# Kernel optimization log

Measured on AMD Instinct MI355X. Metric: run time of the kernel, lower is better.

Reference implementation:

```python
import math
import jax
import jax.numpy as jnp
from jax import lax

D_MODEL = 1024
BATCH = 8
SEQ = 4096
DEPTH = 4

CTX_LEN = 256
GRID_W = 64
NORM_EPS = 1e-6

HYENA_WIDTH = D_MODEL // 2
HYENA_ORDER = 2
HYENA_PROJ = (HYENA_ORDER + 1) * HYENA_WIDTH
SHORT_CONV = 3
FILTER_EMB = 33
FILTER_HIDDEN = 64
FILTER_FAST_DECAY = 0.3
FILTER_SLOW_DECAY = 1.5
FILTER_TARGET = 1e-2

DIFF_HEADS = 4
DIFF_HEAD_DIM = 64
DIFF_V_DIM = 2 * DIFF_HEAD_DIM
DIFF_QK_WIDTH = DIFF_HEADS * 2 * DIFF_HEAD_DIM
DIFF_WIDTH = DIFF_HEADS * DIFF_V_DIM
ROPE_BASE = 10000.0
ATTN_BLOCK = 128

IN_WIDTH = HYENA_PROJ + 2 * DIFF_QK_WIDTH + DIFF_WIDTH
MIX_WIDTH = HYENA_WIDTH + DIFF_WIDTH

POOL_WINDOWS = (2, 4, 8, 16)
POOL_GROUP = D_MODEL // len(POOL_WINDOWS)

N_EXPERTS = 16
EXPERT_FF = 2 * D_MODEL
EC_CAPACITY = 2


def rms_norm(x, g):
    xf = x.astype(jnp.float32)
    y = xf * lax.rsqrt(jnp.mean(xf * xf, axis=-1, keepdims=True) + NORM_EPS)
    return (y * g.astype(jnp.float32)).astype(x.dtype)


def rope_1d(x, pos):
    nf = x.shape[-1] // 2
    inv = ROPE_BASE ** (-jnp.arange(nf, dtype=jnp.float32) / nf)
    ang = pos.astype(jnp.float32)[:, None] * inv[None, :]
    shape = (1, ang.shape[0]) + (1,) * (x.ndim - 3) + (nf,)
    cos = jnp.cos(ang).reshape(shape).astype(x.dtype)
    sin = jnp.sin(ang).reshape(shape).astype(x.dtype)
    x1, x2 = x[..., :nf], x[..., nf:]
    return jnp.concatenate([x1 * cos - x2 * sin, x1 * sin + x2 * cos], axis=-1)


def axial_rope(x, row, col):
    half = x.shape[-1] // 2
    return jnp.concatenate([rope_1d(x[..., :half], row), rope_1d(x[..., half:], col)], axis=-1)


def short_conv_centred(u, w, b):
    L = u.shape[1]
    r = SHORT_CONV // 2
    up = jnp.pad(u, ((0, 0), (r, r), (0, 0)))
    return sum(up[:, j:j + L] * w[j] for j in range(SHORT_CONV)) + b


def hyena_filters(L, w1, b1, w2, b2, w3, b3, freq, wout):
    f32 = jnp.float32
    t = jnp.linspace(0.0, 1.0, L, dtype=f32)[:, None]
    bands = (FILTER_EMB - 1) // 2
    w = 2.0 * math.pi * jnp.arange(L, dtype=f32)[:, None] / L
    f = jnp.linspace(1e-4, bands - 1, bands, dtype=f32)[None, :]
    z = jnp.concatenate([t, jnp.cos(f * w), -jnp.sin(f * w)], axis=-1)
    fr = freq.astype(f32)
    h = jnp.sin(fr * (z @ w1.astype(f32) + b1.astype(f32)))
    h = jnp.sin(fr * (h @ w2.astype(f32) + b2.astype(f32)))
    h = jnp.sin(fr * (h @ w3.astype(f32) + b3.astype(f32)))
    h = h @ wout.astype(f32)
    max_decay = math.log(FILTER_TARGET) / FILTER_FAST_DECAY
    min_decay = math.log(FILTER_TARGET) / FILTER_SLOW_DECAY
    deltas = jnp.abs(jnp.linspace(min_decay, max_decay, HYENA_WIDTH, dtype=f32))
    decay = jnp.exp(-t * deltas[None, :])
    return h.reshape(L, HYENA_ORDER, 2, HYENA_WIDTH) * decay[:, None, None, :]


def long_conv_bidir(u, h_fwd, h_bwd, bias):
    L = u.shape[1]
    n = 2 * L
    uf = u.astype(jnp.float32)
    hf = jnp.fft.rfft(h_fwd, n=n, axis=0)
    hb = jnp.fft.rfft(h_bwd, n=n, axis=0)
    y_f = jnp.fft.irfft(jnp.fft.rfft(uf, n=n, axis=1) * hf, n=n, axis=1)[:, :L]
    y_b = jnp.fft.irfft(jnp.fft.rfft(uf[:, ::-1], n=n, axis=1) * hb, n=n, axis=1)[:, :L][:, ::-1]
    return (y_f + y_b + uf * bias.astype(jnp.float32)).astype(u.dtype)


def hyena_operator(p, conv_w, conv_b, filt, bias):
    uc = short_conv_centred(p, conv_w, conv_b)
    *gates, z = jnp.split(uc, HYENA_ORDER + 1, axis=-1)
    for o, gate in enumerate(gates):
        z = gate * long_conv_bidir(z, filt[:, o, 0], filt[:, o, 1], bias[o])
    return z


def qk_heads(p):
    return p.reshape(p.shape[:2] + (DIFF_HEADS, 2, DIFF_HEAD_DIM))


def v_heads(p):
    return p.reshape(p.shape[:2] + (DIFF_HEADS, DIFF_V_DIM))


def diff_attend(q, k, v, lam):
    s = jnp.einsum('bqhmd,bkhmd->bhmqk', q, k).astype(jnp.float32) * (DIFF_HEAD_DIM ** -0.5)
    p = jax.nn.softmax(s, axis=-1)
    a = p[:, :, 0] - lam * p[:, :, 1]
    return jnp.einsum('bhqk,bkhe->bqhe', a.astype(v.dtype), v)


def latent_diff_attention(q, k_lat, v_lat, k_ctx, v_ctx, lam):
    B, S = q.shape[:2]
    k_all = jnp.concatenate([k_ctx, k_lat], axis=1)
    v_all = jnp.concatenate([v_ctx, v_lat], axis=1)
    nblk = S // ATTN_BLOCK
    qb = jnp.moveaxis(q.reshape((B, nblk, ATTN_BLOCK) + q.shape[2:]), 1, 0)
    o = lax.map(lambda qi: diff_attend(qi, k_all, v_all, lam), qb)
    return jnp.moveaxis(o, 0, 1).reshape((B, S) + o.shape[3:])


def diff_out(o, subln_g, lam_init):
    return (rms_norm(o, subln_g) * (1.0 - lam_init)).reshape(o.shape[:2] + (DIFF_WIDTH,))


def hybrid_mixer(a, ac, ctx_full, lam_init, row, col, w_in, w_out, conv_w, conv_b,
                 filt_params, hy_bias, q_g, k_g, lam_vec, subln_g):
    lv = lam_vec.astype(jnp.float32)
    lam = jnp.exp(jnp.sum(lv[0] * lv[1])) - jnp.exp(jnp.sum(lv[2] * lv[3])) + lam_init
    S = a.shape[1]
    q_off = HYENA_PROJ
    kv_off = HYENA_PROJ + DIFF_QK_WIDTH
    v_off = kv_off + DIFF_QK_WIDTH
    p = a @ w_in
    hy = hyena_operator(p[..., :HYENA_PROJ], conv_w, conv_b, hyena_filters(S, *filt_params), hy_bias)
    q = axial_rope(rms_norm(qk_heads(p[..., q_off:kv_off]), q_g), row, col)
    k = axial_rope(rms_norm(qk_heads(p[..., kv_off:v_off]), k_g), row, col)
    v = v_heads(p[..., v_off:])
    pc = ac @ (w_in if ctx_full else w_in[:, kv_off:])
    pc_kv = pc[..., kv_off:] if ctx_full else pc
    kc = rms_norm(qk_heads(pc_kv[..., :DIFF_QK_WIDTH]), k_g)
    vc = v_heads(pc_kv[..., DIFF_QK_WIDTH:])
    o = latent_diff_attention(q, k, v, kc, vc, lam)
    y = jnp.concatenate([hy, diff_out(o, subln_g, lam_init)], axis=-1) @ w_out
    if not ctx_full:
        return y, None
    Lc = ac.shape[1]
    hyc = hyena_operator(pc[..., :HYENA_PROJ], conv_w, conv_b, hyena_filters(Lc, *filt_params), hy_bias)
    qc = rms_norm(qk_heads(pc[..., q_off:kv_off]), q_g)
    oc = diff_attend(qc, kc, vc, lam)
    yc = jnp.concatenate([hyc, diff_out(oc, subln_g, lam_init)], axis=-1) @ w_out
    return y, yc


def multiscale_pool(h, pool_w, pool_scale):
    B, L, D = h.shape
    hf = h.astype(jnp.float32)
    cs = jnp.concatenate([jnp.zeros((B, 1, D), jnp.float32), jnp.cumsum(hf, axis=1)], axis=1)
    t = jnp.arange(L)
    groups = []
    for gi, w in enumerate(POOL_WINDOWS):
        lo = jnp.clip(t - w // 2, 0, L)
        hi = jnp.clip(t + w // 2, 0, L)
        sl = slice(gi * POOL_GROUP, (gi + 1) * POOL_GROUP)
        cg = cs[..., sl]
        cnt = (hi - lo).astype(jnp.float32)[None, :, None]
        mean = (jnp.take(cg, hi, axis=1) - jnp.take(cg, lo, axis=1)) / cnt
        groups.append(mean - hf[..., sl])
    p = jnp.stack(groups, axis=2).astype(h.dtype)
    y = jnp.einsum('blgc,gcd->blgd', p, pool_w).reshape(B, L, D)
    return y * pool_scale


def expert_choice_ffn(h, router_w, w_gate, w_up, w_down):
    B, n, D = h.shape
    cap = EC_CAPACITY * n // N_EXPERTS
    aff = jax.nn.softmax((h @ router_w).astype(jnp.float32), axis=-1)
    g, idx = lax.top_k(jnp.swapaxes(aff, 1, 2), cap)
    xs = jax.vmap(lambda hb, ib: hb[ib])(h, idx)
    a = jnp.einsum('becd,edf->becf', xs, w_gate)
    u = jnp.einsum('becd,edf->becf', xs, w_up)
    y = jnp.einsum('becf,efd->becd', jax.nn.silu(a) * u, w_down) * g[..., None].astype(h.dtype)
    return jax.vmap(lambda yb, ib: jnp.zeros((n, D), yb.dtype).at[ib.reshape(-1)].add(yb.reshape(-1, D)))(y, idx)


def setup_inputs(seed: int = 0) -> dict:
    key = jax.random.key(seed)
    ks = iter(jax.random.split(key, 32))

    def nrm(shape, scale):
        return jax.random.normal(next(ks), shape, jnp.float32) * scale

    D = D_MODEL
    n_even = (DEPTH + 1) // 2
    n_odd = DEPTH // 2
    return {
        'x': nrm((BATCH, SEQ, D), 1.0),
        'c': nrm((BATCH, D), 1.0),
        'ctx': nrm((BATCH, CTX_LEN, D), 1.0),
        'c_ctx': nrm((D,), 1.0),
        'ada_w': nrm((DEPTH, D, 6 * D), 0.5 * D ** -0.5),
        'ada_b': nrm((DEPTH, 6 * D), 0.02),
        'norm_mix_g': 1.0 + nrm((DEPTH, D), 0.02),
        'norm_ffn_g': 1.0 + nrm((DEPTH, D), 0.02),
        'w_in': nrm((n_even, D, IN_WIDTH), D ** -0.5),
        'w_out': nrm((n_even, MIX_WIDTH, D), MIX_WIDTH ** -0.5),
        'hy_conv_w': nrm((n_even, SHORT_CONV, HYENA_PROJ), SHORT_CONV ** -0.5),
        'hy_conv_b': nrm((n_even, HYENA_PROJ), 0.02),
        'hy_f_w1': nrm((n_even, FILTER_EMB, FILTER_HIDDEN), FILTER_EMB ** -0.5),
        'hy_f_b1': nrm((n_even, FILTER_HIDDEN), 0.02),
        'hy_f_w2': nrm((n_even, FILTER_HIDDEN, FILTER_HIDDEN), FILTER_HIDDEN ** -0.5),
        'hy_f_b2': nrm((n_even, FILTER_HIDDEN), 0.02),
        'hy_f_w3': nrm((n_even, FILTER_HIDDEN, FILTER_HIDDEN), FILTER_HIDDEN ** -0.5),
        'hy_f_b3': nrm((n_even, FILTER_HIDDEN), 0.02),
        'hy_f_freq': 1.0 + nrm((n_even, FILTER_HIDDEN), 0.02),
        'hy_f_wout': nrm((n_even, FILTER_HIDDEN, HYENA_ORDER * 2 * HYENA_WIDTH), 0.05 * FILTER_HIDDEN ** -0.5),
        'hy_bias': nrm((n_even, HYENA_ORDER, HYENA_WIDTH), 0.5),
        'q_norm_g': 1.0 + nrm((n_even, DIFF_HEAD_DIM), 0.02),
        'k_norm_g': 1.0 + nrm((n_even, DIFF_HEAD_DIM), 0.02),
        'diff_lambda': nrm((n_even, 4, DIFF_HEAD_DIM), 0.1),
        'subln_g': 1.0 + nrm((n_even, DIFF_V_DIM), 0.02),
        'pool_w': nrm((n_odd, len(POOL_WINDOWS), POOL_GROUP, POOL_GROUP), POOL_GROUP ** -0.5),
        'pool_scale': 1.0 + nrm((n_odd, D), 0.1),
        'router_w': nrm((DEPTH, D, N_EXPERTS), D ** -0.5),
        'exp_w_gate': nrm((DEPTH, N_EXPERTS, D, EXPERT_FF), D ** -0.5),
        'exp_w_up': nrm((DEPTH, N_EXPERTS, D, EXPERT_FF), D ** -0.5),
        'exp_w_down': nrm((DEPTH, N_EXPERTS, EXPERT_FF, D), EXPERT_FF ** -0.5),
    }


def reference(x, c, ctx, c_ctx, ada_w, ada_b, norm_mix_g, norm_ffn_g, w_in, w_out,
              hy_conv_w, hy_conv_b, hy_f_w1, hy_f_b1, hy_f_w2, hy_f_b2, hy_f_w3, hy_f_b3,
              hy_f_freq, hy_f_wout, hy_bias, q_norm_g, k_norm_g, diff_lambda, subln_g,
              pool_w, pool_scale, router_w, exp_w_gate, exp_w_up, exp_w_down):
    B, S, D = x.shape
    rows = S // GRID_W
    row = jnp.repeat(jnp.arange(rows, dtype=jnp.int32), GRID_W)
    col = jnp.tile(jnp.arange(GRID_W, dtype=jnp.int32), rows)
    last_attn = ((DEPTH - 1) // 2) * 2
    s_lat = jax.nn.silu(c)
    s_ctx = jax.nn.silu(c_ctx)
    h, hc = x, ctx
# ... rest of the reference not shown
```

## Files before the change

kernel.hip:

```cpp
#include <hip/hip_runtime.h>
#include <cstdio>
#include <cstdint>

#ifndef MK_ONE_LAUNCH
#define MK_ONE_LAUNCH 1
#endif

#define GAS __attribute__((address_space(1)))
#define LAS __attribute__((address_space(3)))
typedef unsigned short bf16_t;
typedef short bf16x8 __attribute__((ext_vector_type(8)));
typedef short s16x4 __attribute__((ext_vector_type(4)));
typedef float f32x4 __attribute__((ext_vector_type(4)));
typedef float f32x2 __attribute__((ext_vector_type(2)));
typedef float f32x8 __attribute__((ext_vector_type(8)));
typedef float f32x16 __attribute__((ext_vector_type(16)));
typedef unsigned u32x4 __attribute__((ext_vector_type(4)));
typedef unsigned u32x2 __attribute__((ext_vector_type(2)));

constexpr int NB = 8, SEQ = 4096, CTX = 256, RPB = SEQ + CTX, MT = NB * RPB, DM = 1024, DEPTH = 4;
constexpr int TPB = RPB / 256;
constexpr int HYW = 512, INW = 3072, NE = 16, FF = 2048, CAPL = 512, CAPC = 32, ME = NB * CAPL + NB * CAPC;
constexpr int NWAVES = 8, NTHR = 512;
constexpr float NORM_EPS = 1e-6f;
// ... 583 lines not shown
  const __attribute__((address_space(3))) char* K3 = (const __attribute__((address_space(3))) char*)K_lds;
  qkt(pA0, pA1, K3, qr, r32, hi, mc, negm); partialSM(pA0, pA1, negbound);
#define STEP_CT(t, KS, VS, PQ0, PQ1, PP0, PP1) do { if ((t) + 2 < NT) DMA_TILE((t) + 2); \
    SBAR(); qkt(PQ0, PQ1, K3 + (KS) * (int)SHM_K, qr, r32, hi, mc, negm); finishSM(PP0, PP1, negbound, l_reg, pa0, pa1, pa2, pa3); SBAR(); \
    pv_d0<(VS) * (int)SHM_V>(o, vb0, pa0, pa1, pa2, pa3); partialSM(PQ0, PQ1, negbound); \
    if ((t) + 2 < NT) WAITBAR(4); else WAITBAR(0); } while (0)
  int j = 1;
  for (; j + 3 < NT; j += 4) {
    STEP_CT(j, 1, 0, pB0, pB1, pA0, pA1); STEP_CT(j + 1, 2, 1, pA0, pA1, pB0, pB1); STEP_CT(j + 2, 3, 2, pB0, pB1, pA0, pA1); STEP_CT(j + 3, 0, 3, pA0, pA1, pB0, pB1);
  }
  STEP_CT(j, 1, 0, pB0, pB1, pA0, pA1); STEP_CT(j + 1, 2, 1, pA0, pA1, pB0, pB1);
#undef STEP_CT
  SBAR(); qkt(pB0, pB1, K3 + 3 * (int)SHM_K, qr, r32, hi, mc, negm);
  finishSM(pA0, pA1, negbound, l_reg, pa0, pa1, pa2, pa3); SBAR();
  pv_d0<2 * (int)SHM_V>(o, vb0, pa0, pa1, pa2, pa3); partialSM(pB0, pB1, negbound);
  finishSM(pB0, pB1, negbound, l_reg, pa0, pa1, pa2, pa3); SBAR();
  pv_d0<3 * (int)SHM_V>(o, vb0, pa0, pa1, pa2, pa3);
#undef DMA_TILE
#undef WAITBAR
#undef BOFF
  if (hi == 0) li_l[r32] = l_reg; asm volatile("s_waitcnt lgkmcnt(0)" ::: "memory");
  float rli[16];
#pragma unroll
  for (int r = 0; r < 16; ++r) rli[r] = __builtin_amdgcn_rcpf(li_l[crow(r, hi)]);
#pragma unroll
  for (int d0 = 0; d0 < 4; ++d0)
#pragma unroll
    for (int r = 0; r < 16; ++r) o[d0][r] *= rli[r];
  __syncthreads();
  float* X = (float*)lds + wq * 4096;
  if (mp == 1) {
#pragma unroll
    for (int d0 = 0; d0 < 4; ++d0)
#pragma unroll
      for (int r = 0; r < 16; ++r) X[(d0 * 16 + r) * 64 + lane] = o[d0][r]; }
  __syncthreads();
  if (mp == 0) {
    float ss[16];
#pragma unroll
    for (int r = 0; r < 16; ++r) ss[r] = 0.f;
#pragma unroll
    for (int d0 = 0; d0 < 4; ++d0)
#pragma unroll
      for (int r = 0; r < 16; ++r) { const float d = o[d0][r] - lam * X[(d0 * 16 + r) * 64 + lane]; o[d0][r] = d; ss[r] = fmaf(d, d, ss[r]); }
#pragma unroll
    for (int r = 0; r < 16; ++r) { float s = ss[r]; s += __shfl_xor(s, 1); s += __shfl_xor(s, 2); s += __shfl_xor(s, 4); s += __shfl_xor(s, 8); s += __shfl_xor(s, 16);
      ss[r] = outscale / sqrtf(s * (1.f / 128.f) + 1e-6f); }
    bf16_t* Ow = Ob + (long)(wq * QBLK) * 1024;
#pragma unroll
    for (int d0 = 0; d0 < 4; ++d0) { const float gcol = subg[d0 * 32 + r32];
#pragma unroll
      for (int r = 0; r < 16; ++r) { const unsigned w = cvtpk(o[d0][r] * ss[r] * gcol, 0.f); Ow[(long)crow(r, hi) * 1024 + d0 * 32 + r32] = (bf16_t)(w & 0xffffu); } }
  }
  __syncthreads();
}
#undef KSWZ
#undef SBAR
}

struct Params { const float* in[31]; float* out; unsigned char* ws; int ph_lo, ph_hi; };
enum { I_X = 0, I_C, I_CTX, I_CCTX, I_ADAW, I_ADAB, I_NMG, I_NFG, I_WIN, I_WOUT, I_CONVW, I_CONVB, I_FW1, I_FB1, I_FW2, I_FB2, I_FW3, I_FB3, I_FFREQ, I_FWOUT, I_HYBIAS,
       I_QG, I_KG, I_LAMBDA, I_SUBLN, I_POOLW, I_POOLS, I_ROUTER, I_WGATE, I_WUP, I_WDOWN };
typedef const float* cfptr_t;
typedef __attribute__((address_space(4))) const cfptr_t* katab_t;
struct Frame {
    char* lds; int tid, lane, wave, G, bid, gw, NGW;
    katab_t in; unsigned char* ws;
};
#define WSP(T, off) ((T*)(F.ws + (off)))
__device__ __forceinline__ bool moe_split(int G) { return G % 8 == 0 && G / 8 >= 16; }

constexpr int TR_LDS = 64 * 65 * 4;
__device__ __forceinline__ void tr_load(f32x4 (&v)[16], const float* W, int N, int k0, int n0, int lane) {
    const int kr = lane >> 4, nc = lane & 15;
#pragma unroll
    for (int i = 0; i < 16; ++i) v[i] = __builtin_nontemporal_load((const f32x4*)(W + (size_t)(k0 + 4 * i + kr) * N + n0 + 4 * nc));
}
__device__ __forceinline__ void tr_store(const f32x4 (&v)[16], bf16_t* WT, int ldt, int k0, int orow0, float* scr, int lane, int hi_off = 0) {
    const int kr = lane >> 4, nc = lane & 15;
#pragma unroll
    for (int i = 0; i < 16; ++i) { float* d = scr + (4 * i + kr) * 65 + 4 * nc; d[0] = v[i][0]; d[1] = v[i][1]; d[2] = v[i][2]; d[3] = v[i][3]; }
    LDS_WAIT(); asm volatile("" ::: "memory");
    const int nl = lane >> 3, kc = lane & 7;
#pragma unroll
    for (int j = 0; j < 8; ++j) { const int n = nl + 8 * j; const float* s = scr + (8 * kc) * 65 + n;
        u32x4 o; o.x = cvt_pk_bf16(s[0 * 65], s[1 * 65]); o.y = cvt_pk_bf16(s[2 * 65], s[3 * 65]); o.z = cvt_pk_bf16(s[4 * 65], s[5 * 65]); o.w = cvt_pk_bf16(s[6 * 65], s[7 * 65]);
        __builtin_nontemporal_store(o, (u32x4*)(WT + (size_t)(orow0 + n + (j >= 4 ? hi_off : 0)) * ldt + k0 + 8 * kc)); }
    LDS_WAIT(); asm volatile("" ::: "memory");
}
__device__ __forceinline__ void transpose_item(const float* W, int N, bf16_t* WT, int ldt, int k0, int n0, int orow0, float* scr, int lane, int hi_off = 0) {
    f32x4 v[16]; tr_load(v, W, N, k0, n0, lane); tr_store(v, WT, ldt, k0, orow0, scr, lane, hi_off);
}
__device__ __forceinline__ void cvt_matrix(Frame& F, const float* W, int K, int N, bf16_t* WT, int ldt, int orow_base) {
    float* scr = (float*)(F.lds + F.wave * TR_LDS);
    const int nblk = N / 64, nitems = (K / 64) * nblk;
    for (int it = F.gw; it < nitems; it += F.NGW) { const int kb = it / nblk, nb = it % nblk; transpose_item(W, N, WT, ldt, kb * 64, nb * 64, orow_base + nb * 64, scr, F.lane); }
}

__device__ __forceinline__ void norm_mod_store(const f32x4 (&v)[4], float rstd, const float* g, const float* sc, const float* sh, bf16_t* orow, int lane) {
#pragma unroll
    for (int j = 0; j < 4; ++j) { const int col = 4 * lane + 256 * j;
        const f32x4 gg = *(const f32x4*)(g + col), s1 = *(const f32x4*)(sc + col), s0 = *(const f32x4*)(sh + col);
        f32x4 y = v[j] * rstd * gg * (s1 + 1.f) + s0;
        u32x2 w; w.x = cvt_pk_bf16(y[0], y[1]); w.y = cvt_pk_bf16(y[2], y[3]); st8(orow + col, w); }
}
__device__ __forceinline__ float row_rstd(const f32x4 (&v)[4]) {
    float s = 0.f;
// ... 353 lines not shown
            float xm = __shfl_up(x3, 1), xp = __shfl_down(x0, 1); if (F.lane == 0) xm = 0.f; if (F.lane == 63) xp = 0.f;
            const float y0 = w0 * xm + w1 * x0 + w2 * x1 + bs, y1 = w0 * x0 + w1 * x1 + w2 * x2 + bs, y2 = w0 * x1 + w1 * x2 + w2 * x3 + bs, y3 = w0 * x2 + w1 * x3 + w2 * xp + bs;
            if (part == 0) { xg[0][0] = y0; xg[0][1] = y1; xg[0][2] = y2; xg[0][3] = y3; } else if (part == 1) { xg[1][0] = y0; xg[1][1] = y1; xg[1][2] = y2; xg[1][3] = y3; } else { v[0] = y0; v[1] = y1; v[2] = y2; v[3] = y3; } }
#pragma unroll
        for (int o = 0; o < 2; ++o) {
            LDS_WAIT(); __builtin_amdgcn_wave_barrier();
#pragma unroll
            for (int i = 0; i < 4; ++i) us[F.lane * 4 + i] = v[i];
#pragma unroll
            for (int i = 0; i < 8; ++i) gs[F.lane + 64 * i] = GRC[((size_t)c * 2 + o) * 512 + F.lane + 64 * i];
            LDS_WAIT(); __builtin_amdgcn_wave_barrier();
            float y[4] = {0.f, 0.f, 0.f, 0.f};
            for (int s = 0; s < CTX; ++s) { const float uv = us[s];
#pragma unroll
                for (int i = 0; i < 4; ++i) y[i] = fmaf(gs[256 - (F.lane * 4 + i) + s], uv, y[i]); }
#pragma unroll
            for (int i = 0; i < 4; ++i) v[i] = xg[o][i] * y[i];
        }
#pragma unroll
        for (int i = 0; i < 4; ++i) A[((size_t)b * RPB + F.lane * 4 + i) * DM + c] = f2bf(v[i]);
    }
}
__device__ __forceinline__ void ph_attn(Frame& F, int e, int l, bool with_ctx, int i0, int i1) {
    const bf16_t* QB = WSP(bf16_t, WS_QB); const bf16_t* KB = WSP(bf16_t, WS_KB); const bf16_t* VB = WSP(bf16_t, WS_P) + 5 * ((size_t)MT * 512); bf16_t* A = WSP(bf16_t, WS_ABUF);
    const float* lv = F.in[I_LAMBDA] + e * 4 * 64; const float lam_init = 0.8f - 0.6f * expf(-0.3f * (float)l);
    const float* sg = F.in[I_SUBLN] + e * 128;
    int ln = F.lane; asm volatile("" : "+v"(ln));
    float mq = fabsf(F.in[I_QG][e * 64 + ln]), mk = fabsf(F.in[I_KG][e * 64 + ln]);
#pragma unroll
    for (int o = 1; o < 64; o <<= 1) { mq = fmaxf(mq, __shfl_xor(mq, o)); mk = fmaxf(mk, __shfl_xor(mk, o)); }
    const float lam = expf(wave_sum(lv[ln] * lv[64 + ln])) - expf(wave_sum(lv[128 + ln] * lv[192 + ln])) + lam_init;
    const float negbound = -(8.f * 1.4426950408889634f) * mq * mk * 1.0001f;
    const float lam_s = __builtin_bit_cast(float, __builtin_amdgcn_readfirstlane(__builtin_bit_cast(int, lam))), nb_s = __builtin_bit_cast(float, __builtin_amdgcn_readfirstlane(__builtin_bit_cast(int, negbound))),
                osc_s = __builtin_bit_cast(float, __builtin_amdgcn_readfirstlane(__builtin_bit_cast(int, 1.f - lam_init)));
    const int nun = NB * 4 * 32 + (with_ctx ? NB * 4 * 2 : 0);
    const int vcu = (F.G % 8 == 0) ? (F.bid % 8) * (F.G / 8) + F.bid / 8 : F.bid;
    for (int i = i0; i < i1; ++i) { const int u = vcu + i * F.G; if (u >= nun) break;
        int b, h, row0, seq;
        if (u < NB * 4 * 32) { const int bh = u >> 5, qb = u & 31; b = bh >> 2; h = bh & 3; row0 = b * RPB + CTX + qb * 128; seq = RPB; }
        else { const int v = u - NB * 4 * 32, bh = v >> 1, qb = v & 1; b = bh >> 2; h = bh & 3; row0 = b * RPB + qb * 128; seq = CTX; }
        const size_t kbase = (size_t)b * RPB * 512 + h * 128, qbase = (size_t)row0 * 512 + h * 128;
        att::attn_unit(QB + qbase, KB + kbase, VB + kbase, A + (size_t)row0 * DM + 512 + h * 128, lam_s, osc_s, sg, nb_s, seq, F.lds);
    }
}
__device__ __forceinline__ void ph_mix(Frame& F, int e, int l, bool with_ctx) {
    bf16_t* A = WSP(bf16_t, WS_ABUF);
    { bf16_t* tl = (bf16_t*)F.lds;
      const bf16_t* HY = WSP(bf16_t, WS_HYT) + 3 * ((size_t)NB * 512 * SEQ);
      const int cl = F.tid >> 3, ch = F.tid & 7; constexpr int NIT = NB * 8 * 64;
      auto src = [&](int item) { const int tb = item & 63, cbk = (item >> 6) & 7, b = item >> 9; return (const u32x4*)(HY + ((size_t)b * 512 + cbk * 64 + cl) * SEQ + tb * 64 + ch * 8); };
      u32x4 cur = {0u, 0u, 0u, 0u}; if (F.bid < NIT) cur = *src(F.bid);
      for (int item = F.bid; item < NIT; item += F.G) { const int tb = item & 63, cbk = (item >> 6) & 7, b = item >> 9, t0 = tb * 64, c0 = cbk * 64;
          u32x4 nxt = {0u, 0u, 0u, 0u}; if (item + F.G < NIT) nxt = *src(item + F.G);
          __syncthreads();
          *(u32x4*)(tl + cl * 72 + ch * 8) = cur;
          __syncthreads();
          { const int tloc = F.tid >> 3, cc = F.tid & 7; unsigned short v[8];
#pragma unroll
            for (int i = 0; i < 8; ++i) v[i] = tl[(cc * 8 + i) * 72 + tloc];
            u32x4 w; w.x = v[0] | ((unsigned)v[1] << 16); w.y = v[2] | ((unsigned)v[3] << 16); w.z = v[4] | ((unsigned)v[5] << 16); w.w = v[6] | ((unsigned)v[7] << 16);
            st16(A + ((size_t)b * RPB + CTX + t0 + tloc) * DM + c0 + cc * 8, w); }
          cur = nxt; } }
}

__device__ __forceinline__ void ph_router(Frame& F, int l, bool with_ctx) {
    float* rw = (float*)F.lds;
    const float* R = F.in[I_ROUTER] + (size_t)l * DM * NE;
    __syncthreads();
    for (int i = F.tid; i < DM * NE; i += NTHR) { const int col = i >> 4, ex = i & 15; rw[ex * DM + col] = R[i]; }
    __syncthreads();
    const h16_t* H = WSP(h16_t, WS_H); float* AFF = WSP(float, WS_AFF); bf16_t* FIN = WSP(bf16_t, WS_XS);
    const float* g = F.in[I_NFG] + l * DM; const float* mods = WSP(float, WS_MODS) + (size_t)l * 9 * 6144;
    const int lane = F.lane, ex = ((lane >> 5) & 1) * 8 + ((lane >> 4) & 1) * 4 + ((lane >> 3) & 1) * 2 + ((lane >> 2) & 1);
    for (int r0 = F.gw; r0 < MT; r0 += 2 * F.NGW) {
        f32x4 v[2][4]; bool ok[2]; int rb[2], rj[2];
#pragma unroll
        for (int q = 0; q < 2; ++q) { const int r = r0 + q * F.NGW; rb[q] = r / RPB; rj[q] = r - rb[q] * RPB; ok[q] = r < MT && !(rj[q] < CTX && !with_ctx);
#pragma unroll
            for (int jj = 0; jj < 4; ++jj) v[q][jj] = (f32x4){0.f, 0.f, 0.f, 0.f};
            if (ok[q]) { const u32x2* src = (const u32x2*)(H + (size_t)r * DM);
#pragma unroll
                for (int jj = 0; jj < 4; ++jj) v[q][jj] = h4_f32(src[lane + 64 * jj]); } }
#pragma unroll
        for (int q = 0; q < 2; ++q) { if (!ok[q]) continue;
            const int r = r0 + q * F.NGW, b = rb[q], j = rj[q];
            const float rstd = row_rstd(v[q]); const float* mb = mods + (size_t)(j < CTX ? 8 : b) * 6144;
#pragma unroll
            for (int jj = 0; jj < 4; ++jj) { const int col = 4 * lane + 256 * jj; const f32x4 gg = *(const f32x4*)(g + col), s1 = *(const f32x4*)(mb + 4 * 1024 + col), s0 = *(const f32x4*)(mb + 3 * 1024 + col);
                v[q][jj] = v[q][jj] * rstd * gg * (s1 + 1.f) + s0; }
            { bf16_t* fo = FIN + (size_t)r * DM;
#pragma unroll
              for (int jj = 0; jj < 4; ++jj) { u32x2 w; w.x = cvt_pk_bf16(v[q][jj][0], v[q][jj][1]); w.y = cvt_pk_bf16(v[q][jj][2], v[q][jj][3]); st8(fo + 4 * lane + 256 * jj, w); } } }
        float a[2][16]; int lo4 = 4 * lane; asm volatile("" : "+v"(lo4)); const float* rwl = rw + lo4;
#pragma unroll
        for (int e2 = 0; e2 < 16; ++e2) { float t0 = 0.f, t1 = 0.f;
#pragma unroll
            for (int jj = 0; jj < 4; ++jj) { const f32x4 w = *(const f32x4*)(rwl + e2 * DM + 256 * jj);
                t0 += (v[0][jj][0] * w[0] + v[0][jj][1] * w[1]) + (v[0][jj][2] * w[2] + v[0][jj][3] * w[3]);
                t1 += (v[1][jj][0] * w[0] + v[1][jj][1] * w[1]) + (v[1][jj][2] * w[2] + v[1][jj][3] * w[3]); }
            if ((e2 & 3) == 3) asm volatile("" : "+v"(t0), "+v"(t1), "+v"(a[0][e2 - 1]), "+v"(a[1][e2 - 1]), "+v"(a[0][e2 - 2]), "+v"(a[1][e2 - 2]), "+v"(a[0][e2 - 3]), "+v"(a[1][e2 - 3]) :: "memory");
            a[0][e2] = t0; a[1][e2] = t1; }
#pragma unroll
        for (int q = 0; q < 2; ++q) { if (!ok[q]) continue;
            const int b = rb[q], j = rj[q];
#pragma unroll
            for (int i = 0; i < 8; ++i) { const bool hb = lane & 32; const float keep = hb ? a[q][8 + i] : a[q][i], send = hb ? a[q][i] : a[q][8 + i]; a[q][i] = keep + __shfl_xor(send, 32); }
#pragma unroll
            for (int i = 0; i < 4; ++i) { const bool hb = lane & 16; const float keep = hb ? a[q][4 + i] : a[q][i], send = hb ? a[q][i] : a[q][4 + i]; a[q][i] = keep + __shfl_xor(send, 16); }
#pragma unroll
            for (int i = 0; i < 2; ++i) { const bool hb = lane & 8; const float keep = hb ? a[q][2 + i] : a[q][i], send = hb ? a[q][i] : a[q][2 + i]; a[q][i] = keep + __shfl_xor(send, 8); }
            { const bool hb = lane & 4; const float keep = hb ? a[q][1] : a[q][0], send = hb ? a[q][0] : a[q][1]; a[q][0] = keep + __shfl_xor(send, 4); }
            float lgt = a[q][0]; lgt += __shfl_xor(lgt, 2); lgt += __shfl_xor(lgt, 1);
            float mx = lgt;
#pragma unroll
            for (int o = 4; o < 64; o <<= 1) mx = fmaxf(mx, __shfl_xor(mx, o));
            const float ev = expf(lgt - mx); float se = ev;
#pragma unroll
            for (int o = 4; o < 64; o <<= 1) se += __shfl_xor(se, o);
            if ((lane & 3) == 0) AFF[((size_t)b * NE + ex) * RPB + j] = ev / se; }
    }
}
__device__ __forceinline__ void ph_topk(Frame& F, bool with_ctx) {
    unsigned* cnt = (unsigned*)F.lds;
    const float* AFF = WSP(float, WS_AFF); int* TOK = WSP(int, WS_TOKROW); float* PG = WSP(float, WS_PGATE); int* SLOT = WSP(int, WS_SLOT);
    const int nprob = NB * NE * (with_ctx ? 2 : 1);
    for (int pr = F.bid; pr < nprob; pr += F.G) {
        const int kind = pr / (NB * NE), be = pr % (NB * NE), b = be / NE, e = be % NE;
        const int n = kind ? CTX : SEQ, cap = kind ? CAPC : CAPL, j0 = kind ? 0 : CTX;
        const float* av = AFF + ((size_t)b * NE + e) * RPB + j0;
        unsigned key[8];
#pragma unroll
        for (int k = 0; k < 8; ++k) { const int idx = F.tid * 8 + k; key[k] = idx < n ? __float_as_uint(av[idx]) : 0u; }
        const bool act = F.tid * 8 < n;
        unsigned T = 0u; int it = 0;
#pragma unroll 1
        for (int bit = 30; bit >= 0; --bit, ++it) { const unsigned cand = T | (1u << bit); unsigned c = 0u;
#pragma unroll
            for (int k = 0; k < 8; ++k) c += (act && key[k] >= cand) ? 1u : 0u;
#pragma unroll
            for (int o = 1; o < 64; o <<= 1) c += __shfl_xor(c, o);
            unsigned* slot = cnt + (it & 1) * 8; if (F.lane == 0) slot[F.wave] = c;
            __syncthreads();
            unsigned tot = 0u;
#pragma unroll
            for (int w = 0; w < 8; ++w) tot += slot[w];
            if (tot >= (unsigned)cap) T = cand; }
        __syncthreads();
        unsigned gt = 0u, eq = 0u;
#pragma unroll
        for (int k = 0; k < 8; ++k) { gt += (act && key[k] > T) ? 1u : 0u; eq += (act && key[k] == T) ? 1u : 0u; }
        unsigned eqx = eq, gts = gt;
#pragma unroll
        for (int o = 1; o < 64; o <<= 1) { const unsigned t = __shfl_up(eqx, o); if (F.lane >= o) eqx += t; gts += __shfl_xor(gts, o); }
        if (F.lane == 63) cnt[16 + F.wave] = eqx; if (F.lane == 0) cnt[24 + F.wave] = gts;
        __syncthreads();
        unsigned eqbase = 0u, gttot = 0u;
#pragma unroll
        for (int w = 0; w < 8; ++w) { if (w < F.wave) eqbase += cnt[16 + w]; gttot += cnt[24 + w]; }
        const unsigned need = (unsigned)cap - gttot;
        unsigned eqrank = eqbase + eqx - eq;
        unsigned sel = 0u, selmask = 0u;
#pragma unroll
        for (int k = 0; k < 8; ++k) { bool s = act && key[k] > T; if (act && key[k] == T) { s = eqrank < need; ++eqrank; } if (s) { ++sel; selmask |= 1u << k; } }
        unsigned sx = sel;
#pragma unroll
        for (int o = 1; o < 64; o <<= 1) { const unsigned t = __shfl_up(sx, o); if (F.lane >= o) sx += t; }
        __syncthreads();
        if (F.lane == 63) cnt[16 + F.wave] = sx;
        __syncthreads();
        unsigned sbase = 0u;
#pragma unroll
        for (int w = 0; w < 8; ++w) if (w < F.wave) sbase += cnt[16 + w];
        unsigned pos = sbase + sx - sel;
        const int rrbase = kind ? NB * CAPL + b * CAPC : b * CAPL;
#pragma unroll
        for (int k = 0; k < 8; ++k) { const int idx = F.tid * 8 + k; if (idx < n) { int sl = -1;
                if (selmask & (1u << k)) { sl = rrbase + (int)pos; TOK[(size_t)e * ME + sl] = b * RPB + j0 + idx; PG[(size_t)e * ME + sl] = __uint_as_float(key[k]); ++pos; }
                SLOT[((size_t)b * RPB + j0 + idx) * NE + e] = sl; } }
        __syncthreads();
    }
}
__device__ __forceinline__ void ph_combine(Frame& F, int l, bool with_ctx, bool dry = false) {
    const bool split = with_ctx && moe_split(F.G); const bf16_t* YP2 = WSP(bf16_t, WS_OBUF);
    h16_t* H = WSP(h16_t, WS_H); const int* SLOT = WSP(int, WS_SLOT); const bf16_t* YP = WSP(bf16_t, WS_YP); bf16_t* A = WSP(bf16_t, WS_ABUF);
    const float* mods = WSP(float, WS_MODS) + (size_t)l * 9 * 6144; const float* modsn = mods + 9 * 6144; const float* gn = F.in[I_NMG] + (l + 1) * DM; float* out = ((float*)F.in[31]);
    const int lane = F.lane;
    constexpr int NR = 4;
    for (int r0 = F.gw; r0 < MT; r0 += NR * F.NGW) {
        int rb[NR], rj[NR], myslot[NR]; bool ok[NR]; u32x2 hv[NR][4];
#pragma unroll
        for (int q = 0; q < NR; ++q) { const int r = r0 + q * F.NGW; rb[q] = r / RPB; rj[q] = r - rb[q] * RPB; ok[q] = r < MT && !(rj[q] < CTX && !with_ctx); myslot[q] = -1;
            if (ok[q]) { myslot[q] = SLOT[((size_t)rb[q] * RPB + rj[q]) * NE + (lane & 15)]; const u32x2* hp = (const u32x2*)(H + (size_t)r * DM);
#pragma unroll
// ... 26 lines not shown
#pragma unroll
                    for (int jj = 0; jj < 4; ++jj) { const u32x2 w = __builtin_nontemporal_load(yp0 + lane + 64 * jj); s[jj][0] += bflo(w.x); s[jj][1] += bfhi(w.x); s[jj][2] += bflo(w.y); s[jj][3] += bfhi(w.y); } } }
            const float* mb = mods + (size_t)(isctx ? 8 : b) * 6144; f32x4 v[4];
#pragma unroll
            for (int jj = 0; jj < 4; ++jj) { const int col = 4 * lane + 256 * jj; v[jj] = h4_f32(hv[q][jj]) + *(const f32x4*)(mb + 5 * 1024 + col) * s[jj]; }
            if (l == DEPTH - 1) { f32x4* op = (f32x4*)(out + ((size_t)b * SEQ + (j - CTX)) * DM);
#pragma unroll
                for (int jj = 0; jj < 4; ++jj) st16f(op + lane + 64 * jj, v[jj]);
            } else { u32x2* hp = (u32x2*)(H + (size_t)r * DM);
#pragma unroll
                for (int jj = 0; jj < 4; ++jj) st8(hp + lane + 64 * jj, f32_h4(v[jj]));
                const float rstd = row_rstd(v); const float* mn = modsn + (size_t)(isctx ? 8 : b) * 6144;
                norm_mod_store(v, rstd, gn, mn + 1024, mn, A + (size_t)r * DM, lane); }
        }
    }
}
__device__ __forceinline__ void ph_pool_in(Frame& F, bool with_ctx) {
    const bf16_t* A = WSP(bf16_t, WS_ABUF); bf16_t* PB = WSP(bf16_t, WS_P); bf16_t* tile = (bf16_t*)F.lds;
    const int nlat = NB * 64 * 4, ntot = nlat + (with_ctx ? NB * 4 * 4 : 0);
    auto decode = [&](int item, int& b, int& tb, int& gi, int& L, int& base) {
        if (item < nlat) { b = item >> 8; tb = (item >> 2) & 63; gi = item & 3; L = SEQ; base = b * RPB + CTX; }
        else { const int v = item - nlat; b = v >> 4; tb = (v >> 2) & 3; gi = v & 3; L = CTX; base = b * RPB; } };
    auto fetch = [&](int item, u32x4 (&pre)[5]) { int b, tb, gi, L, base; decode(item, b, tb, gi, L, base); const int hw = 1 << gi, t0 = tb * 64, nrows = 64 + 2 * hw;
#pragma unroll
        for (int k = 0; k < 5; ++k) { const int i = F.tid + k * NTHR, rr = i >> 5, ch = i & 31, t = t0 - hw + rr; u32x4 v = {0u, 0u, 0u, 0u};
            if (i < nrows * 32 && t >= 0 && t < L) v = *(const u32x4*)(A + (size_t)(base + t) * DM + gi * 256 + ch * 8);
            pre[k] = v; } };
    u32x4 cur[5], nxt[5];
    if (F.bid < ntot) fetch(F.bid, cur);
    for (int item = F.bid; item < ntot; item += F.G) {
        int b, tb, gi, L, base; decode(item, b, tb, gi, L, base);
        const int hw = 1 << gi, t0 = tb * 64, nrows = 64 + 2 * hw;
        if (item + F.G < ntot) fetch(item + F.G, nxt);
        __syncthreads();
#pragma unroll
        for (int k = 0; k < 5; ++k) { const int i = F.tid + k * NTHR, rr = i >> 5, ch = i & 31; if (i < nrows * 32) *(u32x4*)(tile + rr * 264 + ch * 8) = cur[k]; }
        __syncthreads();
        const int tr = F.tid >> 3, t = t0 + tr, lo = max(t - hw, 0), hi = min(t + hw, L); const float inv = 1.f / (float)(hi - lo);
#pragma unroll
        for (int k = 0; k < 4; ++k) { const int ch = (F.tid & 7) + 8 * k; float s[8];
#pragma unroll
            for (int q = 0; q < 8; ++q) s[q] = 0.f;
            for (int rr = tr; rr < tr + 2 * hw; ++rr) { const u32x4 w = *(const u32x4*)(tile + rr * 264 + ch * 8);
                s[0] += bflo(w.x); s[1] += bfhi(w.x); s[2] += bflo(w.y); s[3] += bfhi(w.y); s[4] += bflo(w.z); s[5] += bfhi(w.z); s[6] += bflo(w.w); s[7] += bfhi(w.w); }
            const u32x4 me = *(const u32x4*)(tile + (tr + hw) * 264 + ch * 8);
            u32x4 o; o.x = cvt_pk_bf16(s[0] * inv - bflo(me.x), s[1] * inv - bfhi(me.x)); o.y = cvt_pk_bf16(s[2] * inv - bflo(me.y), s[3] * inv - bfhi(me.y));
            o.z = cvt_pk_bf16(s[4] * inv - bflo(me.z), s[5] * inv - bfhi(me.z)); o.w = cvt_pk_bf16(s[6] * inv - bflo(me.w), s[7] * inv - bfhi(me.w));
            st16(PB + (size_t)(base + t) * DM + gi * 256 + ch * 8, o); }
#pragma unroll
        for (int k = 0; k < 5; ++k) cur[k] = nxt[k];
    }
}

__device__ __forceinline__ void ph_pool_gemm(Frame& F, int e, int l, bool with_ctx) {
    const bf16_t* A = WSP(bf16_t, WS_ABUF); h16_t* H = WSP(h16_t, WS_H); const bf16_t* WT = WSP(bf16_t, WS_POOLT) + (size_t)e * 1024 * 256;
    const float* gate_l = WSP(float, WS_MODS) + (size_t)l * 9 * 6144 + 2 * 1024; const float* scale = F.in[I_POOLS] + e * DM;
    bf16_t* tile = (bf16_t*)F.lds;
    bf16_t* pbt = tile + 80 * 264;
    float* ct = (float*)(F.lds + (80 + 64) * 264 * 2);
    const int nlat = NB * 64 * 4, ntot = nlat + (with_ctx ? NB * 4 * 4 : 0);
    auto decode = [&](int item, int& b, int& tb, int& gi, int& L, int& base) {
        if (item < nlat) { b = item >> 8; tb = (item >> 2) & 63; gi = item & 3; L = SEQ; base = b * RPB + CTX; }
        else { const int v = item - nlat; b = v >> 4; tb = (v >> 2) & 3; gi = v & 3; L = CTX; base = b * RPB; } };
    auto fetch = [&](int item, u32x4 (&pre)[5]) { int b, tb, gi, L, base; decode(item, b, tb, gi, L, base); const int hw = 1 << gi, t0 = tb * 64, nrows = 64 + 2 * hw;
#pragma unroll
        for (int k = 0; k < 5; ++k) { const int i = F.tid + k * NTHR, rr = i >> 5, ch = i & 31, t = t0 - hw + rr; u32x4 v = {0u, 0u, 0u, 0u};
            if (i < nrows * 32 && t >= 0 && t < L) v = *(const u32x4*)(A + (size_t)(base + t) * DM + gi * 256 + ch * 8);
            pre[k] = v; } };
    const int lane = F.lane, wv = F.wave, fr = lane & 15, fg = lane >> 4;
#define LBAR() asm volatile("s_waitcnt lgkmcnt(0)\n\ts_barrier" ::: "memory")
    u32x4 cur[5], nxt[5];
    if (F.bid < ntot) fetch(F.bid, cur);
    for (int item = F.bid; item < ntot; item += F.G) {
        int b, tb, gi, L, base; decode(item, b, tb, gi, L, base);
        const int hw = 1 << gi, t0 = tb * 64, nrows = 64 + 2 * hw;
        if (item + F.G < ntot) fetch(item + F.G, nxt);
        bf16x8 bw[8][2];
#pragma unroll
        for (int ks = 0; ks < 8; ++ks)
#pragma unroll
            for (int nb = 0; nb < 2; ++nb) bw[ks][nb] = *(const bf16x8*)(WT + (size_t)(gi * 256 + 32 * wv + 16 * nb + fr) * 256 + 32 * ks + 8 * fg);
        const int erow = F.tid >> 5, ech = F.tid & 31; h16_t* hp = H + (size_t)(base + t0 + erow) * DM + gi * 256 + ech * 8;
        u32x4 hraw[4];
#pragma unroll
        for (int m = 0; m < 4; ++m) hraw[m] = *(const u32x4*)(hp + (size_t)(16 * m) * DM);
        const float* gp = gate_l + (size_t)(L == CTX ? 8 : b) * 6144 + gi * 256 + ech * 8; const float* sp = scale + gi * 256 + ech * 8;
        const f32x4 gs0 = *(const f32x4*)gp * *(const f32x4*)sp, gs1 = *(const f32x4*)(gp + 4) * *(const f32x4*)(sp + 4);
        LBAR();
#pragma unroll
        for (int k = 0; k < 5; ++k) { const int i = F.tid + k * NTHR, rr = i >> 5, ch = i & 31; if (i < nrows * 32) *(u32x4*)(tile + rr * 264 + ch * 8) = cur[k]; }
        LBAR();
        { const int tr = F.tid >> 3, t = t0 + tr, lo = max(t - hw, 0), hi = min(t + hw, L); const float inv = 1.f / (float)(hi - lo);
#pragma unroll
          for (int k = 0; k < 4; ++k) { const int ch = (F.tid & 7) + 8 * k; float s[8];
#pragma unroll
            for (int q = 0; q < 8; ++q) s[q] = 0.f;
            for (int rr = tr; rr < tr + 2 * hw; ++rr) { const u32x4 w = *(const u32x4*)(tile + rr * 264 + ch * 8);
                s[0] += bflo(w.x); s[1] += bfhi(w.x); s[2] += bflo(w.y); s[3] += bfhi(w.y); s[4] += bflo(w.z); s[5] += bfhi(w.z); s[6] += bflo(w.w); s[7] += bfhi(w.w); }
            const u32x4 me = *(const u32x4*)(tile + (tr + hw) * 264 + ch * 8);
            u32x4 o; o.x = cvt_pk_bf16(s[0] * inv - bflo(me.x), s[1] * inv - bfhi(me.x)); o.y = cvt_pk_bf16(s[2] * inv - bflo(me.y), s[3] * inv - bfhi(me.y));
            o.z = cvt_pk_bf16(s[4] * inv - bflo(me.z), s[5] * inv - bfhi(me.z)); o.w = cvt_pk_bf16(s[6] * inv - bflo(me.w), s[7] * inv - bfhi(me.w));
            *(u32x4*)(pbt + tr * 264 + ch * 8) = o; } }
        LBAR();
        f32x4 acc[4][2];
#pragma unroll
        for (int m = 0; m < 4; ++m)
#pragma unroll
            for (int nb = 0; nb < 2; ++nb) acc[m][nb] = (f32x4){0.f, 0.f, 0.f, 0.f};
#pragma unroll
        for (int ks = 0; ks < 8; ++ks) { bf16x8 af[4];
#pragma unroll
            for (int m = 0; m < 4; ++m) af[m] = *(const bf16x8*)(pbt + (16 * m + fr) * 264 + 32 * ks + 8 * fg);
#pragma unroll
            for (int m = 0; m < 4; ++m)
#pragma unroll
                for (int nb = 0; nb < 2; ++nb) acc[m][nb] = __builtin_amdgcn_mfma_f32_16x16x32_bf16(af[m], bw[ks][nb], acc[m][nb], 0, 0, 0); }
#pragma unroll
        for (int m = 0; m < 4; ++m)
#pragma unroll
            for (int nb = 0; nb < 2; ++nb)
#pragma unroll
                for (int i = 0; i < 4; ++i) ct[(16 * m + 4 * fg + i) * 260 + 32 * wv + 16 * nb + fr] = acc[m][nb][i];
        LBAR();
#pragma unroll
        for (int m = 0; m < 4; ++m) { const float* cp = ct + (erow + 16 * m) * 260 + ech * 8; const f32x4 c0 = *(const f32x4*)cp, c1 = *(const f32x4*)(cp + 4);
            const f32x4 h0 = h4_f32((u32x2){hraw[m].x, hraw[m].y}), h1 = h4_f32((u32x2){hraw[m].z, hraw[m].w});
            const u32x2 o0 = f32_h4(h0 + gs0 * c0), o1 = f32_h4(h1 + gs1 * c1);
            *(u32x4*)(hp + (size_t)(16 * m) * DM) = (u32x4){o0.x, o0.y, o1.x, o1.y}; }
#pragma unroll
        for (int k = 0; k < 5; ++k) cur[k] = nxt[k];
    }
#undef LBAR
}

#ifndef ENMASK
#define ENMASK 0xFFFFFFFFu
#endif
#ifndef RPTMASK
#define RPTMASK 0u
#endif
#define EN(k, ...) do { if constexpr ((ENMASK >> (k)) & 1u) { if constexpr ((RPTMASK >> (k)) & 1u) { _Pragma("unroll 1") for (int rep_ = 0; rep_ < 2; ++rep_) { __VA_ARGS__ __syncthreads(); } } else { __VA_ARGS__ } } } while (0);
constexpr int NPHASES = 2 + 2 * 9 + 2 * 6;
__device__ __forceinline__ int opaque_tid() { int t = threadIdx.x; asm volatile("" : "+v"(t)); return t; }
__device__ __forceinline__ void mkframe(Frame& F, char* lds) {
    F.lds = lds; F.tid = opaque_tid(); F.lane = F.tid & 63; F.wave = __builtin_amdgcn_readfirstlane(F.tid >> 6);
    F.G = gridDim.x; F.bid = blockIdx.x; F.gw = F.bid * NWAVES + F.wave; F.NGW = F.G * NWAVES;
    int z = 0; asm volatile("" : "+s"(z));
    F.in = (katab_t)((__attribute__((address_space(4))) const unsigned char*)__builtin_amdgcn_kernarg_segment_ptr() + z); F.ws = (unsigned char*)F.in[32];
}
__global__ void __launch_bounds__(NTHR, 2) mk_fwd(Params prm) {
    extern __shared__ __attribute__((aligned(16))) unsigned char lds_raw[];
    volatile LAS unsigned* MISC = (volatile LAS unsigned*)((LAS unsigned char*)lds_raw + MISC_OFF);
    if (threadIdx.x < 64) MISC[threadIdx.x] = 0u;
    __syncthreads();
    const int lo = prm.ph_lo, hi = prm.ph_hi;
// ... 106 lines not shown
```

Measured before the change: 6.480 ms.

## Specialize pooling windows with sliding sums and trim barriers and topk reductions

Replaces the generic per-row window-sum loop in the pooling GEMM phase with templated per-window variants. The wider windows use a sliding running sum over 4-row strips, which cuts redundant LDS reads. It also splits the weight-fragment loads around the pooling work, staggers group order per batch to spread load, and swaps the shuffle-based count reduction in top-k for ballot+popcount. Several __syncthreads are replaced with explicit lgkmcnt waits plus s_barrier, and the router keeps all lanes in the shuffle reductions while masking only the store. The risks are higher register pressure from the unrolled buffers and subtle correctness issues in the sliding-window indexing.

```diff
diff --git a/kernel.hip b/kernel.hip
--- a/kernel.hip
+++ b/kernel.hip
@@ -659,7 +659,7 @@
 #pragma unroll
       for (int r = 0; r < 16; ++r) { const unsigned w = cvtpk(o[d0][r] * ss[r] * gcol, 0.f); Ow[(long)crow(r, hi) * 1024 + d0 * 32 + r32] = (bf16_t)(w & 0xffffu); } }
   }
-  __syncthreads();
+  asm volatile("s_waitcnt lgkmcnt(0)\n\ts_barrier" ::: "memory");
 }
 #undef KSWZ
 #undef SBAR
@@ -1119,9 +1119,9 @@
       u32x4 cur = {0u, 0u, 0u, 0u}; if (F.bid < NIT) cur = *src(F.bid);
       for (int item = F.bid; item < NIT; item += F.G) { const int tb = item & 63, cbk = (item >> 6) & 7, b = item >> 9, t0 = tb * 64, c0 = cbk * 64;
           u32x4 nxt = {0u, 0u, 0u, 0u}; if (item + F.G < NIT) nxt = *src(item + F.G);
-          __syncthreads();
+          asm volatile("s_waitcnt lgkmcnt(0)\n\ts_barrier" ::: "memory");
           *(u32x4*)(tl + cl * 72 + ch * 8) = cur;
-          __syncthreads();
+          asm volatile("s_waitcnt lgkmcnt(0)\n\ts_barrier" ::: "memory");
           { const int tloc = F.tid >> 3, cc = F.tid & 7; unsigned short v[8];
 #pragma unroll
             for (int i = 0; i < 8; ++i) v[i] = tl[(cc * 8 + i) * 72 + tloc];
@@ -1168,7 +1168,7 @@
             if ((e2 & 3) == 3) asm volatile("" : "+v"(t0), "+v"(t1), "+v"(a[0][e2 - 1]), "+v"(a[1][e2 - 1]), "+v"(a[0][e2 - 2]), "+v"(a[1][e2 - 2]), "+v"(a[0][e2 - 3]), "+v"(a[1][e2 - 3]) :: "memory");
             a[0][e2] = t0; a[1][e2] = t1; }
 #pragma unroll
-        for (int q = 0; q < 2; ++q) { if (!ok[q]) continue;
+        for (int q = 0; q < 2; ++q) {
             const int b = rb[q], j = rj[q];
 #pragma unroll
             for (int i = 0; i < 8; ++i) { const bool hb = lane & 32; const float keep = hb ? a[q][8 + i] : a[q][i], send = hb ? a[q][i] : a[q][8 + i]; a[q][i] = keep + __shfl_xor(send, 32); }
@@ -1184,7 +1184,7 @@
             const float ev = expf(lgt - mx); float se = ev;
 #pragma unroll
             for (int o = 4; o < 64; o <<= 1) se += __shfl_xor(se, o);
-            if ((lane & 3) == 0) AFF[((size_t)b * NE + ex) * RPB + j] = ev / se; }
+            if (ok[q] && (lane & 3) == 0) AFF[((size_t)b * NE + ex) * RPB + j] = ev / se; }
     }
 }
 __device__ __forceinline__ void ph_topk(Frame& F, bool with_ctx) {
@@ -1203,9 +1203,7 @@
 #pragma unroll 1
         for (int bit = 30; bit >= 0; --bit, ++it) { const unsigned cand = T | (1u << bit); unsigned c = 0u;
 #pragma unroll
-            for (int k = 0; k < 8; ++k) c += (act && key[k] >= cand) ? 1u : 0u;
-#pragma unroll
-            for (int o = 1; o < 64; o <<= 1) c += __shfl_xor(c, o);
+            for (int k = 0; k < 8; ++k) c += (unsigned)__builtin_popcountll(__ballot(act && key[k] >= cand));
             unsigned* slot = cnt + (it & 1) * 8; if (F.lane == 0) slot[F.wave] = c;
             __syncthreads();
             unsigned tot = 0u;
@@ -1338,6 +1336,44 @@
     }
 }
 
+template <int HW> __device__ __forceinline__ void pool_row(const bf16_t* tile, bf16_t* pbt, int tr, int tid, float inv) {
+#pragma unroll
+    for (int k = 0; k < 4; ++k) { const int ch = (tid & 7) + 8 * k; u32x4 w[2 * HW];
+#pragma unroll
+        for (int rr = 0; rr < 2 * HW; ++rr) w[rr] = *(const u32x4*)(tile + (tr + rr) * 264 + ch * 8);
+        float s[8];
+#pragma unroll
+        for (int q = 0; q < 8; ++q) s[q] = 0.f;
+#pragma unroll
+        for (int rr = 0; rr < 2 * HW; ++rr) { s[0] += bflo(w[rr].x); s[1] += bfhi(w[rr].x); s[2] += bflo(w[rr].y); s[3] += bfhi(w[rr].y); s[4] += bflo(w[rr].z); s[5] += bfhi(w[rr].z); s[6] += bflo(w[rr].w); s[7] += bfhi(w[rr].w); }
+        const u32x4 me = w[HW];
+        u32x4 o; o.x = cvt_pk_bf16(s[0] * inv - bflo(me.x), s[1] * inv - bfhi(me.x)); o.y = cvt_pk_bf16(s[2] * inv - bflo(me.y), s[3] * inv - bfhi(me.y));
+        o.z = cvt_pk_bf16(s[4] * inv - bflo(me.z), s[5] * inv - bfhi(me.z)); o.w = cvt_pk_bf16(s[6] * inv - bflo(me.w), s[7] * inv - bfhi(me.w));
+        *(u32x4*)(pbt + tr * 264 + ch * 8) = o; }
+}
+template <int HW> __device__ __forceinline__ void pool_strip(const bf16_t* tile, bf16_t* pbt, int tid, int t0, int L) {
+    const int ch = tid & 31, r0 = (tid >> 5) * 4; u32x4 w[2 * HW];
+    float s[8];
+#pragma unroll
+    for (int q = 0; q < 8; ++q) s[q] = 0.f;
+#define POOL_ACC(W, SG) do { s[0] += SG bflo((W).x); s[1] += SG bfhi((W).x); s[2] += SG bflo((W).y); s[3] += SG bfhi((W).y); s[4] += SG bflo((W).z); s[5] += SG bfhi((W).z); s[6] += SG bflo((W).w); s[7] += SG bfhi((W).w); } while (0)
+#pragma unroll
+    for (int b0 = 0; b0 < 2 * HW; b0 += 4) {
+#pragma unroll
+        for (int rr = b0; rr < b0 + 4 && rr < 2 * HW; ++rr) w[rr] = *(const u32x4*)(tile + (r0 + rr) * 264 + ch * 8);
+#pragma unroll
+        for (int rr = b0; rr < b0 + 4 && rr < 2 * HW; ++rr) POOL_ACC(w[rr], +);
+        __builtin_amdgcn_sched_barrier(0); }
+#pragma unroll
+    for (int i = 0; i < 4; ++i) {
+        if (i > 0) { const u32x4 wn = *(const u32x4*)(tile + (r0 + i - 1 + 2 * HW) * 264 + ch * 8); const u32x4 wo = (i - 1 < 2 * HW) ? w[(i - 1 < 2 * HW) ? i - 1 : 0] : *(const u32x4*)(tile + (r0 + i - 1) * 264 + ch * 8); POOL_ACC(wo, -); POOL_ACC(wn, +); }
+        const int t = t0 + r0 + i, lo = max(t - HW, 0), hi = min(t + HW, L); const float inv = 1.f / (float)(hi - lo);
+        const u32x4 me = (i + HW < 2 * HW) ? w[(i + HW < 2 * HW) ? i + HW : 0] : *(const u32x4*)(tile + (r0 + i + HW) * 264 + ch * 8);
+        u32x4 o; o.x = cvt_pk_bf16(s[0] * inv - bflo(me.x), s[1] * inv - bfhi(me.x)); o.y = cvt_pk_bf16(s[2] * inv - bflo(me.y), s[3] * inv - bfhi(me.y));
+        o.z = cvt_pk_bf16(s[4] * inv - bflo(me.z), s[5] * inv - bfhi(me.z)); o.w = cvt_pk_bf16(s[6] * inv - bflo(me.w), s[7] * inv - bfhi(me.w));
+        *(u32x4*)(pbt + (r0 + i) * 264 + ch * 8) = o; }
+#undef POOL_ACC
+}
 __device__ __forceinline__ void ph_pool_gemm(Frame& F, int e, int l, bool with_ctx) {
     const bf16_t* A = WSP(bf16_t, WS_ABUF); h16_t* H = WSP(h16_t, WS_H); const bf16_t* WT = WSP(bf16_t, WS_POOLT) + (size_t)e * 1024 * 256;
     const float* gate_l = WSP(float, WS_MODS) + (size_t)l * 9 * 6144 + 2 * 1024; const float* scale = F.in[I_POOLS] + e * DM;
@@ -1346,7 +1382,7 @@
     float* ct = (float*)(F.lds + (80 + 64) * 264 * 2);
     const int nlat = NB * 64 * 4, ntot = nlat + (with_ctx ? NB * 4 * 4 : 0);
     auto decode = [&](int item, int& b, int& tb, int& gi, int& L, int& base) {
-        if (item < nlat) { b = item >> 8; tb = (item >> 2) & 63; gi = item & 3; L = SEQ; base = b * RPB + CTX; }
+        if (item < nlat) { b = item >> 8; tb = (item >> 2) & 63; gi = (item + b) & 3; L = SEQ; base = b * RPB + CTX; }
         else { const int v = item - nlat; b = v >> 4; tb = (v >> 2) & 3; gi = v & 3; L = CTX; base = b * RPB; } };
     auto fetch = [&](int item, u32x4 (&pre)[5]) { int b, tb, gi, L, base; decode(item, b, tb, gi, L, base); const int hw = 1 << gi, t0 = tb * 64, nrows = 64 + 2 * hw;
 #pragma unroll
@@ -1363,30 +1399,26 @@
         if (item + F.G < ntot) fetch(item + F.G, nxt);
         bf16x8 bw[8][2];
 #pragma unroll
-        for (int ks = 0; ks < 8; ++ks)
+        for (int ks = 0; ks < 4; ++ks)
 #pragma unroll
             for (int nb = 0; nb < 2; ++nb) bw[ks][nb] = *(const bf16x8*)(WT + (size_t)(gi * 256 + 32 * wv + 16 * nb + fr) * 256 + 32 * ks + 8 * fg);
         const int erow = F.tid >> 5, ech = F.tid & 31; h16_t* hp = H + (size_t)(base + t0 + erow) * DM + gi * 256 + ech * 8;
         u32x4 hraw[4];
 #pragma unroll
         for (int m = 0; m < 4; ++m) hraw[m] = *(const u32x4*)(hp + (size_t)(16 * m) * DM);
+        LBAR();
+#pragma unroll
+        for (int k = 0; k < 5; ++k) { const int i = F.tid + k * NTHR, rr = i >> 5, ch = i & 31; if (i < nrows * 32) *(u32x4*)(tile + rr * 264 + ch * 8) = cur[k]; }
+        LBAR();
+        if (gi == 0) { const int tr = F.tid >> 3, t = t0 + tr, lo = max(t - hw, 0), hi = min(t + hw, L); pool_row<1>(tile, pbt, tr, F.tid, 1.f / (float)(hi - lo)); }
+        else if (gi == 1) pool_strip<2>(tile, pbt, F.tid, t0, L); else if (gi == 2) pool_strip<4>(tile, pbt, F.tid, t0, L); else pool_strip<8>(tile, pbt, F.tid, t0, L);
         const float* gp = gate_l + (size_t)(L == CTX ? 8 : b) * 6144 + gi * 256 + ech * 8; const float* sp = scale + gi * 256 + ech * 8;
         const f32x4 gs0 = *(const f32x4*)gp * *(const f32x4*)sp, gs1 = *(const f32x4*)(gp + 4) * *(const f32x4*)(sp + 4);
-        LBAR();
-#pragma unroll
-        for (int k = 0; k < 5; ++k) { const int i = F.tid + k * NTHR, rr = i >> 5, ch = i & 31; if (i < nrows * 32) *(u32x4*)(tile + rr * 264 + ch * 8) = cur[k]; }
-        LBAR();
-        { const int tr = F.tid >> 3, t = t0 + tr, lo = max(t - hw, 0), hi = min(t + hw, L); const float inv = 1.f / (float)(hi - lo);
-#pragma unroll
-          for (int k = 0; k < 4; ++k) { const int ch = (F.tid & 7) + 8 * k; float s[8];
-#pragma unroll
-            for (int q = 0; q < 8; ++q) s[q] = 0.f;
-            for (int rr = tr; rr < tr + 2 * hw; ++rr) { const u32x4 w = *(const u32x4*)(tile + rr * 264 + ch * 8);
-                s[0] += bflo(w.x); s[1] += bfhi(w.x); s[2] += bflo(w.y); s[3] += bfhi(w.y); s[4] += bflo(w.z); s[5] += bfhi(w.z); s[6] += bflo(w.w); s[7] += bfhi(w.w); }
-            const u32x4 me = *(const u32x4*)(tile + (tr + hw) * 264 + ch * 8);
-            u32x4 o; o.x = cvt_pk_bf16(s[0] * inv - bflo(me.x), s[1] * inv - bfhi(me.x)); o.y = cvt_pk_bf16(s[2] * inv - bflo(me.y), s[3] * inv - bfhi(me.y));
-            o.z = cvt_pk_bf16(s[4] * inv - bflo(me.z), s[5] * inv - bfhi(me.z)); o.w = cvt_pk_bf16(s[6] * inv - bflo(me.w), s[7] * inv - bfhi(me.w));
-            *(u32x4*)(pbt + tr * 264 + ch * 8) = o; } }
+        asm volatile("" ::: "memory");
+#pragma unroll
+        for (int ks = 4; ks < 8; ++ks)
+#pragma unroll
+            for (int nb = 0; nb < 2; ++nb) bw[ks][nb] = *(const bf16x8*)(WT + (size_t)(gi * 256 + 32 * wv + 16 * nb + fr) * 256 + 32 * ks + 8 * fg);
         LBAR();
         f32x4 acc[4][2];
 #pragma unroll
```

New measurement: 6.362 ms. No clear change (-1.8%).
